# Kernel tuning notes

Measured on AMD Instinct MI355X. Metric: run time of the kernel, lower is better.

## Reference

```python
"""Hybrid streaming-encoder residual block (DEPTH layers, pre-RMSNorm, parallel gated branches).

Each layer: h = RMSNorm(x); one combined input projection of h feeds three parallel branches
  A: chunked softmax attention (8 heads x 128) over a 9-chunk key band (own chunk + 8 previous),
     per-head QK-RMSNorm, learned per-head bias indexed by clipped relative distance;
  B: RWKV-7 time mixing (16 heads x 64): token-shift lerp, data-dependent decay, in-context
     learning rate, vector-valued delta-rule state update, per-head GroupNorm and bonus term;
  C: cross-attention (4 heads x 256) into 256 RMS-normalised memory tokens, QK-RMSNorm.
Every branch output is multiplied by a SiLU gate path of its own width (from the combined
projection), projected to D_MODEL, merged with per-channel sigmoid gates computed from h
(one gate per branch), then one output projection and the residual add.

Inputs: x (BATCH, SEQ, D_MODEL), mem (BATCH, N_MEM, D_MODEL), per-layer weights stacked on a
leading DEPTH axis. Output: (BATCH, SEQ, D_MODEL).
"""
import numpy as np
import jax
import jax.numpy as jnp
from jax import lax

D_MODEL = 2048
BATCH = 8
SEQ = 2048
DEPTH = 1

CHUNK = 64
N_MEM = 256
NORM_EPS = 1e-6
NEG_INF = -1e30

A_HEADS = 8
A_HEAD_DIM = 128
A_WIDTH = A_HEADS * A_HEAD_DIM
A_LEFT_CHUNKS = 8
A_BAND = (A_LEFT_CHUNKS + 1) * CHUNK
REL_CLIP = 128

B_HEADS = 16
B_HEAD_DIM = 64
B_WIDTH = B_HEADS * B_HEAD_DIM
DECAY_LORA = 64
ICLR_LORA = 64
GN_EPS = 64e-5

C_HEADS = 4
C_HEAD_DIM = 256
C_WIDTH = C_HEADS * C_HEAD_DIM

IN_SPLITS = (A_WIDTH,) * 4 + (B_WIDTH,) * 4 + (DECAY_LORA, ICLR_LORA) + (C_WIDTH,) * 2 + (D_MODEL,) * 3
IN_COLS = sum(IN_SPLITS)


def rms_norm(x, g):
    xf = x.astype(jnp.float32)
    y = xf * lax.rsqrt(jnp.mean(xf * xf, axis=-1, keepdims=True) + NORM_EPS)
    return (y * g.astype(jnp.float32)).astype(x.dtype)


def _rel_index():
    r = np.arange(CHUNK)[:, None]
    m = np.arange(A_BAND)[None, :]
    dist = r + A_LEFT_CHUNKS * CHUNK - m
    return np.clip(dist, -REL_CLIP, REL_CLIP) + REL_CLIP


def chunked_band_attention(q, k, v, rel_bias):
    bsz, s, h, dh = q.shape
    n_chunks = s // CHUNK
    pad = A_LEFT_CHUNKS * CHUNK
    kp = jnp.pad(k, ((0, 0), (pad, 0), (0, 0), (0, 0)))
    vp = jnp.pad(v, ((0, 0), (pad, 0), (0, 0), (0, 0)))
    bias = rel_bias[:, _rel_index()].astype(jnp.float32)
    band_pos = jnp.arange(A_BAND) - pad
    scale = dh ** -0.5

    def one_chunk(c):
        start = c * CHUNK
        qc = lax.dynamic_slice_in_dim(q, start, CHUNK, axis=1)
        kc = lax.dynamic_slice_in_dim(kp, start, A_BAND, axis=1)
        vc = lax.dynamic_slice_in_dim(vp, start, A_BAND, axis=1)
        sc = jnp.einsum('bqhd,bkhd->bhqk', qc, kc, preferred_element_type=jnp.float32) * scale + bias
        valid = (start + band_pos) >= 0
        sc = jnp.where(valid[None, None, None, :], sc, NEG_INF)
        p = jax.nn.softmax(sc, axis=-1)
        return jnp.einsum('bhqk,bkhd->bqhd', p.astype(vc.dtype), vc)

    out = lax.map(one_chunk, jnp.arange(n_chunks))
    return jnp.transpose(out, (1, 0, 2, 3, 4)).reshape(bsz, s, h * dh)


def token_shift_lerp(p, mu):
    prev = jnp.pad(p, ((0, 0), (1, 0), (0, 0)))[:, :-1]
    return p + mu * (prev - p)


def rwkv7_scan(r, decay, k, v, a_vec, b_vec):
    bsz, _, h, n = r.shape

    def step(state, inp):
        r_t, w_t, k_t, v_t, a_t, b_t = inp
        sa = jnp.einsum('bhij,bhj->bhi', state, a_t)
        state = state * w_t[:, :, None, :] + sa[..., None] * b_t[:, :, None, :] + v_t[..., None] * k_t[:, :, None, :]
        return state, jnp.einsum('bhij,bhj->bhi', state, r_t)

    xs = tuple(jnp.moveaxis(t, 1, 0) for t in (r, decay, k, v, a_vec, b_vec))
    s0 = jnp.zeros((bsz, h, n, n), jnp.float32)
    _, out = lax.scan(step, s0, xs)
    return jnp.moveaxis(out, 0, 1)


def rwkv7_time_mix(p_r, p_k, p_v, p_wd, p_ad, mu_rkv, mu_w, mu_a, w0, w2, a0, a2, k_k, k_a, r_k, ln_w, ln_b):
    f = lambda t: t.astype(jnp.float32)
    p_r, p_k, p_v, p_wd, p_ad = f(p_r), f(p_k), f(p_v), f(p_wd), f(p_ad)
    bsz, s, _ = p_r.shape
    r = token_shift_lerp(p_r, f(mu_rkv[0]))
    k = token_shift_lerp(p_k, f(mu_rkv[1]))
    v = token_shift_lerp(p_v, f(mu_rkv[2]))
    wd = token_shift_lerp(p_wd, f(mu_w))
    ad = token_shift_lerp(p_ad, f(mu_a))
    w = -jax.nn.softplus(-(f(w0) + jnp.tanh(wd) @ f(w2))) - 0.5
    decay = jnp.exp(-jnp.exp(w))
    a = jax.nn.sigmoid(f(a0) + ad @ f(a2))
    heads = lambda t: t.reshape(bsz, s, B_HEADS, B_HEAD_DIM)
    kk = heads(k * f(k_k))
    kk = kk * lax.rsqrt(jnp.maximum(jnp.sum(kk * kk, axis=-1, keepdims=True), 1e-24))
    k = k * (1.0 + (a - 1.0) * f(k_a))
    rh, kh, vh, ah, dh = heads(r), heads(k), heads(v), heads(a), heads(decay)
    o = rwkv7_scan(rh, dh, kh, vh, -kk, kk * ah)
    mean = jnp.mean(o, axis=-1, keepdims=True)
    var = jnp.mean(jnp.square(o - mean), axis=-1, keepdims=True)
    o = ((o - mean) * lax.rsqrt(var + GN_EPS)).reshape(bsz, s, B_WIDTH) * f(ln_w) + f(ln_b)
    bonus = jnp.sum(rh * kh * f(r_k), axis=-1, keepdims=True) * vh
    return o + bonus.reshape(bsz, s, B_WIDTH)


def memory_cross_attention(q, mk, mv):
    bsz, s, h, dh = q.shape
    sc = jnp.einsum('bshd,bmhd->bhsm', q, mk, preferred_element_type=jnp.float32) * (dh ** -0.5)
    p = jax.nn.softmax(sc, axis=-1)
    out = jnp.einsum('bhsm,bmhd->bshd', p.astype(mv.dtype), mv)
    return out.reshape(bsz, s, h * dh)


def hybrid_layer(x, mem, norm_g, w_in, a_q_g, a_k_g, a_rel_bias, w_up_a,
                 b_mu_rkv, b_mu_w, b_mu_a, b_w0, b_w2, b_a0, b_a2, b_k_k, b_k_a, b_r_k,
                 b_ln_w, b_ln_b, w_up_b, mem_norm_g, w_mem_kv, c_q_g, c_k_g, w_up_c, w_o):
    bsz, s, _ = x.shape
    h = rms_norm(x, norm_g)
    proj = h @ w_in
    offsets = np.cumsum(np.array(IN_SPLITS))[:-1].tolist()
    (aq, ak, av, az, br, bk, bv, bz, bwd, bad, cq, cz, ga, gb, gc) = jnp.split(proj, offsets, axis=-1)

    aq = rms_norm(aq.reshape(bsz, s, A_HEADS, A_HEAD_DIM), a_q_g)
    ak = rms_norm(ak.reshape(bsz, s, A_HEADS, A_HEAD_DIM), a_k_g)
    av = av.reshape(bsz, s, A_HEADS, A_HEAD_DIM)
    ya = chunked_band_attention(aq, ak, av, a_rel_bias) * jax.nn.silu(az)

    yb = rwkv7_time_mix(br, bk, bv, bwd, bad, b_mu_rkv, b_mu_w, b_mu_a, b_w0, b_w2, b_a0, b_a2,
                        b_k_k, b_k_a, b_r_k, b_ln_w, b_ln_b).astype(x.dtype) * jax.nn.silu(bz)

    m = rms_norm(mem, mem_norm_g)
    mk, mv = jnp.split(m @ w_mem_kv, 2, axis=-1)
    mk = rms_norm(mk.reshape(bsz, N_MEM, C_HEADS, C_HEAD_DIM), c_k_g)
    mv = mv.reshape(bsz, N_MEM, C_HEADS, C_HEAD_DIM)
    cq = rms_norm(cq.reshape(bsz, s, C_HEADS, C_HEAD_DIM), c_q_g)
    yc = memory_cross_attention(cq, mk, mv) * jax.nn.silu(cz)

    merged = (jax.nn.sigmoid(ga) * (ya @ w_up_a)
              + jax.nn.sigmoid(gb) * (yb @ w_up_b)
              + jax.nn.sigmoid(gc) * (yc @ w_up_c))
    return x + merged @ w_o


def setup_inputs(seed: int = 0) -> dict:
    key = jax.random.key(seed)
    ks = jax.random.split(key, 32)
    nrm = lambda k, shape, sc: jax.random.normal(k, shape, jnp.float32) * sc
    L = DEPTH
    return {
        "x": nrm(ks[0], (BATCH, SEQ, D_MODEL), 1.0),
        "mem": nrm(ks[1], (BATCH, N_MEM, D_MODEL), 1.0),
        "norm_g": 1.0 + nrm(ks[2], (L, D_MODEL), 0.1),
        "w_in": nrm(ks[3], (L, D_MODEL, IN_COLS), D_MODEL ** -0.5),
        "a_q_g": 1.0 + nrm(ks[4], (L, A_HEAD_DIM), 0.1),
        "a_k_g": 1.0 + nrm(ks[5], (L, A_HEAD_DIM), 0.1),
        "a_rel_bias": nrm(ks[6], (L, A_HEADS, 2 * REL_CLIP + 1), 0.5),
        "w_up_a": nrm(ks[7], (L, A_WIDTH, D_MODEL), A_WIDTH ** -0.5),
        "b_mu_rkv": jax.random.uniform(ks[8], (L, 3, B_WIDTH), jnp.float32),
        "b_mu_w": jax.random.uniform(ks[9], (L, DECAY_LORA), jnp.float32),
        "b_mu_a": jax.random.uniform(ks[10], (L, ICLR_LORA), jnp.float32),
        "b_w0": jax.random.uniform(ks[11], (L, B_WIDTH), jnp.float32, minval=-3.0, maxval=0.5),
        "b_w2": nrm(ks[12], (L, DECAY_LORA, B_WIDTH), 0.1),
        "b_a0": nrm(ks[13], (L, B_WIDTH), 0.5),
        "b_a2": nrm(ks[14], (L, ICLR_LORA, B_WIDTH), 0.1),
        "b_k_k": 0.85 + nrm(ks[15], (L, B_WIDTH), 0.05),
        "b_k_a": 1.0 + nrm(ks[16], (L, B_WIDTH), 0.05),
        "b_r_k": nrm(ks[17], (L, B_HEADS, B_HEAD_DIM), 0.1),
        "b_ln_w": 1.0 + nrm(ks[18], (L, B_WIDTH), 0.1),
        "b_ln_b": nrm(ks[19], (L, B_WIDTH), 0.02),
        "w_up_b": nrm(ks[20], (L, B_WIDTH, D_MODEL), B_WIDTH ** -0.5),
        "mem_norm_g": 1.0 + nrm(ks[21], (L, D_MODEL), 0.1),
        "w_mem_kv": nrm(ks[22], (L, D_MODEL, 2 * C_WIDTH), D_MODEL ** -0.5),
        "c_q_g": 1.0 + nrm(ks[23], (L, C_HEAD_DIM), 0.1),
        "c_k_g": 1.0 + nrm(ks[24], (L, C_HEAD_DIM), 0.1),
        "w_up_c": nrm(ks[25], (L, C_WIDTH, D_MODEL), C_WIDTH ** -0.5),
        "w_o": nrm(ks[26], (L, D_MODEL, D_MODEL), D_MODEL ** -0.5),
    }


def reference(x, mem, norm_g, w_in, a_q_g, a_k_g, a_rel_bias, w_up_a,
              b_mu_rkv, b_mu_w, b_mu_a, b_w0, b_w2, b_a0, b_a2, b_k_k, b_k_a, b_r_k,
              b_ln_w, b_ln_b, w_up_b, mem_norm_g, w_mem_kv, c_q_g, c_k_g, w_up_c, w_o):
    for l in range(DEPTH):
        x = hybrid_layer(x, mem, norm_g[l], w_in[l], a_q_g[l], a_k_g[l], a_rel_bias[l], w_up_a[l],
                         b_mu_rkv[l], b_mu_w[l], b_mu_a[l], b_w0[l], b_w2[l], b_a0[l], b_a2[l],
                         b_k_k[l], b_k_a[l], b_r_k[l], b_ln_w[l], b_ln_b[l], w_up_b[l],
                         mem_norm_g[l], w_mem_kv[l], c_q_g[l], c_k_g[l], w_up_c[l], w_o[l])
    return x
```

## Files before the change

kernel.hip:

```cpp
#include <hip/hip_runtime.h>
#include <hip/hip_cooperative_groups.h>
#include <cstdio>
namespace cg = cooperative_groups;

#define DI __device__ __forceinline__
#define LAS __attribute__((address_space(3)))
typedef unsigned short bf16_t;
typedef short bf16x8 __attribute__((ext_vector_type(8)));
typedef float f32x2 __attribute__((ext_vector_type(2)));
typedef float f32x4 __attribute__((ext_vector_type(4)));
typedef float f32x16 __attribute__((ext_vector_type(16)));
typedef unsigned u32x2 __attribute__((ext_vector_type(2)));
typedef unsigned u32x4 __attribute__((ext_vector_type(4)));
typedef __bf16 bf16v2 __attribute__((ext_vector_type(2)));

constexpr int T_TOK = 16384, DM = 2048, SEQ = 2048, NB = 8, NMEM = 256;
constexpr int INC = 16512;
constexpr int NTHREADS = 512;
constexpr int LDS_BYTES = 139264;

constexpr size_t SZ_WT = (size_t)INC * DM * 2;
constexpr size_t OFF_WT = 0;
constexpr size_t OFF_WMEM = OFF_WT + SZ_WT;
constexpr size_t OFF_WUA = OFF_WMEM + (size_t)2048 * 2048 * 2;
constexpr size_t OFF_WUB = OFF_WUA + (size_t)2048 * 1024 * 2;
constexpr size_t OFF_WUC = OFF_WUB + (size_t)2048 * 1024 * 2;
constexpr size_t OFF_WO = OFF_WUC + (size_t)2048 * 1024 * 2;
constexpr size_t OFF_H = OFF_WO + (size_t)2048 * 2048 * 2;
constexpr size_t OFF_M = OFF_H + (size_t)T_TOK * 2048 * 2;
constexpr size_t OFF_PA = OFF_M + (size_t)2048 * 2048 * 2;
constexpr size_t OFF_PB = OFF_PA + (size_t)T_TOK * 3072 * 2;
constexpr size_t OFF_PL = OFF_PB + (size_t)T_TOK * 4096 * 2;
constexpr size_t OFF_PC = OFF_PL + (size_t)T_TOK * 256 * 2;
constexpr size_t OFF_VT = OFF_PC + (size_t)T_TOK * 2048 * 2;
constexpr size_t OFF_MK = OFF_VT + (size_t)1024 * T_TOK * 2;
constexpr size_t OFF_MVT = OFF_MK + (size_t)2048 * 1024 * 2;
constexpr size_t OFF_CTR = OFF_MVT + (size_t)1024 * 2048 * 2;
constexpr size_t WS_END = OFF_CTR + 256;
constexpr size_t OFF_MERGED = OFF_PA;
constexpr size_t OFF_SCR = OFF_PB;
constexpr size_t SCR_PER_WG = 2 * 131072;
constexpr size_t OFF_YA = 0, OFF_YB = (size_t)T_TOK * 1024 * 2, OFF_YC = 2 * OFF_YB;

struct Params {
    const float* in[27];
    float* out;
    unsigned char* ws;
    int G; int pad;
};
enum { I_X = 0, I_MEM, I_NORMG, I_WIN, I_AQG, I_AKG, I_RELB, I_WUPA, I_MURKV, I_MUW, I_MUA, I_W0, I_W2, I_A0, I_A2, I_KK, I_KA, I_RK, I_LNW, I_LNB, I_WUPB,
       I_MEMG, I_WMEMKV, I_CQG, I_CKG, I_WUPC, I_WO };

DI unsigned pack2(float lo, float hi) { f32x2 v = {lo, hi}; bf16v2 b = __builtin_convertvector(v, bf16v2); return __builtin_bit_cast(unsigned, b); }
DI float bflo(unsigned u) { return __uint_as_float(u << 16); }
DI float bfhi(unsigned u) { return __uint_as_float(u & 0xffff0000u); }
DI float sigmoidf_(float x) { return __builtin_amdgcn_rcpf(1.0f + __expf(-x)); }
DI float siluf_(float x) { return x * sigmoidf_(x); }
DI float wave_sum(float v) {
#pragma unroll
    for (int o = 32; o > 0; o >>= 1) v += __shfl_xor(v, o);
    return v;
}
template <int CTRL> DI float dpp_mov(float x) { return __int_as_float(__builtin_amdgcn_update_dpp(0, __float_as_int(x), CTRL, 0xf, 0xf, false)); }
DI float reduce8(float x) {
    x += dpp_mov<0xB1>(x);
    x += dpp_mov<0x4E>(x);
    x += dpp_mov<0x141>(x);
    return x;
}
DI int crow(int i, int h) { return (i & 3) + 8 * (i >> 2) + 4 * h; }
#define MFMA32(a, b, c) __builtin_amdgcn_mfma_f32_32x32x16_bf16((a), (b), (c), 0, 0, 0)

DI void transpose_tile(const float* __restrict__ src, bf16_t* __restrict__ dst, int R, int C, int tr, int tc, float* lds) {
    const int tid = threadIdx.x;
    const int r = tid >> 3, cs = (tid & 7) * 8;
    const float* sp = src + (size_t)(tr * 64 + r) * C + tc * 64 + cs;
    f32x4 v0 = *(const f32x4*)sp, v1 = *(const f32x4*)(sp + 4);
    float* lp = lds + r * 65 + cs;
    lp[0] = v0[0]; lp[1] = v0[1]; lp[2] = v0[2]; lp[3] = v0[3]; lp[4] = v1[0]; lp[5] = v1[1]; lp[6] = v1[2]; lp[7] = v1[3];
    __syncthreads();
    const int c = tid >> 3, ks = (tid & 7) * 8;
    u32x4 o;
    o[0] = pack2(lds[(ks + 0) * 65 + c], lds[(ks + 1) * 65 + c]);
    o[1] = pack2(lds[(ks + 2) * 65 + c], lds[(ks + 3) * 65 + c]);
    o[2] = pack2(lds[(ks + 4) * 65 + c], lds[(ks + 5) * 65 + c]);
    o[3] = pack2(lds[(ks + 6) * 65 + c], lds[(ks + 7) * 65 + c]);
    *(u32x4*)(dst + (size_t)(tc * 64 + c) * R + tr * 64 + ks) = o;
    __syncthreads();
}
DI void rmsnorm_row2048(const float* __restrict__ x, const float* __restrict__ g, bf16_t* __restrict__ out, int lane) {
    f32x4 v[8]; float ss = 0.f;
#pragma unroll
    for (int i = 0; i < 8; ++i) { v[i] = ((const f32x4*)x)[i * 64 + lane]; ss += v[i][0] * v[i][0] + v[i][1] * v[i][1] + v[i][2] * v[i][2] + v[i][3] * v[i][3]; }
    ss = wave_sum(ss);
    const float rstd = rsqrtf(ss * (1.0f / 2048.0f) + 1e-6f);
#pragma unroll
    for (int i = 0; i < 8; ++i) {
        const f32x4 g4 = ((const f32x4*)g)[i * 64 + lane];
        u32x2 o; o[0] = pack2(v[i][0] * rstd * g4[0], v[i][1] * rstd * g4[1]); o[1] = pack2(v[i][2] * rstd * g4[2], v[i][3] * rstd * g4[3]);
        ((u32x2*)out)[i * 64 + lane] = o;
    }
}
DI void phase0(const Params& p, unsigned char* smem) {
    float* lds = (float*)smem;
    const int G = p.G, c = blockIdx.x;
    if (c == 0 && threadIdx.x == 0) *(unsigned*)(p.ws + OFF_CTR) = 0u;
    constexpr int N_WIN = 32 * 258, N_SQ = 32 * 32, N_UP = 16 * 32;
    constexpr int NTR = N_WIN + N_SQ + 3 * N_UP + N_SQ;
    for (int u = c; u < NTR; u += G) {
        int l = u;
        if (l < N_WIN) { transpose_tile(p.in[I_WIN], (bf16_t*)(p.ws + OFF_WT), 2048, INC, l & 31, l >> 5, lds); continue; }
        l -= N_WIN;
        if (l < N_SQ) { transpose_tile(p.in[I_WMEMKV], (bf16_t*)(p.ws + OFF_WMEM), 2048, 2048, l & 31, l >> 5, lds); continue; }
        l -= N_SQ;
        if (l < 3 * N_UP) {
            const int w = l / N_UP; l -= w * N_UP;
            const float* src = w == 0 ? p.in[I_WUPA] : (w == 1 ? p.in[I_WUPB] : p.in[I_WUPC]);
            bf16_t* dst = (bf16_t*)(p.ws + (w == 0 ? OFF_WUA : (w == 1 ? OFF_WUB : OFF_WUC)));
            transpose_tile(src, dst, 1024, 2048, l & 15, l >> 4, lds); continue;
        }
        l -= 3 * N_UP;
        transpose_tile(p.in[I_WO], (bf16_t*)(p.ws + OFF_WO), 2048, 2048, l & 31, l >> 5, lds);
    }
    const int wid = threadIdx.x >> 6, lane = threadIdx.x & 63;
    for (int rg = c; rg < (T_TOK + 2048) / 8; rg += G) {
        const int row = rg * 8 + wid;
        if (row < T_TOK) rmsnorm_row2048(p.in[I_X] + (size_t)row * 2048, p.in[I_NORMG], (bf16_t*)(p.ws + OFF_H) + (size_t)row * 2048, lane);
        else rmsnorm_row2048(p.in[I_MEM] + (size_t)(row - T_TOK) * 2048, p.in[I_MEMG], (bf16_t*)(p.ws + OFF_M) + (size_t)(row - T_TOK) * 2048, lane);
    }
}

constexpr int BM = 256, BK = 64, HALF = 128, HTB = HALF * BK * 2;
DI int lds_byte(int r, int c) { const int st = (r >> 4) * 2 + (c >> 5), rr = r & 15, cc = c & 31, ob = rr * 64 + cc * 2; return st * 1024 + (ob ^ (((ob >> 9) & 1) << 5)); }
DI void stage_rc(int b, int& R, int& C) { const int st = b / 1024, sb = b % 1024, swz = sb ^ (((sb >> 9) & 1) << 5); R = (st >> 1) * 16 + swz / 64; C = (st & 1) * 32 + (swz % 64) / 2; }

enum { EPI_BF16 = 0, EPI_UP = 1, EPI_GATE = 2, EPI_OUT = 4 };
struct Unit { const char* A; const char* B; char* C; int K; int ldc; int kind; int aux; const float* X; };

DI void epilogue(const f32x4 (&acc)[2][2][4][2], const Unit& u, int wr, int wc, int fr, int fq, int tid, char* scr) {
    if (u.kind == EPI_BF16) {
#pragma unroll
        for (int ai = 0; ai < 2; ++ai)
#pragma unroll
            for (int m = 0; m < 4; ++m) {
                bf16_t* rowp = (bf16_t*)u.C + (size_t)(ai * 128 + wr * 64 + m * 16 + fr) * u.ldc + wc * 32 + 4 * fq;
#pragma unroll
                for (int bj = 0; bj < 2; ++bj)
#pragma unroll
                    for (int n = 0; n < 2; ++n) {
                        const f32x4 a = acc[ai][bj][m][n]; u32x2 o; o[0] = pack2(a[0], a[1]); o[1] = pack2(a[2], a[3]);
                        *(u32x2*)(rowp + bj * 128 + n * 16) = o;
                    }
            }
    } else if (u.kind == EPI_OUT) {
#pragma unroll
        for (int ai = 0; ai < 2; ++ai)
#pragma unroll
            for (int m = 0; m < 4; ++m) {
                const size_t ro = (size_t)(ai * 128 + wr * 64 + m * 16 + fr) * 2048 + wc * 32 + 4 * fq;
#pragma unroll
                for (int bj = 0; bj < 2; ++bj)
#pragma unroll
                    for (int n = 0; n < 2; ++n) {
                        const f32x4 xv = *(const f32x4*)(u.X + ro + bj * 128 + n * 16);
                        *(f32x4*)((float*)u.C + ro + bj * 128 + n * 16) = acc[ai][bj][m][n] + xv;
                    }
            }
    } else if (u.kind == EPI_UP) {
        u32x2* sp = (u32x2*)scr + tid;
#pragma unroll
        for (int ai = 0; ai < 2; ++ai)
#pragma unroll
            for (int m = 0; m < 4; ++m) {
                asm volatile("" : "+v"(sp) : : "memory");
#pragma unroll
                for (int bj = 0; bj < 2; ++bj)
#pragma unroll
                    for (int n = 0; n < 2; ++n) {
                        const f32x4 a = acc[ai][bj][m][n];
                        u32x2 o; o[0] = pack2(a[0], a[1]); o[1] = pack2(a[2], a[3]);
                        sp[(bj * 2 + n) * 512] = o;
                    }
                sp += 4 * 512;
            }
    } else {
        u32x2* sp = (u32x2*)scr + tid;
        const int mode = u.aux;
#pragma unroll
        for (int ai = 0; ai < 2; ++ai)
#pragma unroll
            for (int m = 0; m < 4; ++m) {
                asm volatile("" : "+v"(sp) : : "memory");
                __builtin_amdgcn_sched_barrier(0);
                bf16_t* rowp = (bf16_t*)u.C + (size_t)(ai * 128 + wr * 64 + m * 16 + fr) * u.ldc + wc * 32 + 4 * fq;
#pragma unroll
                for (int bj = 0; bj < 2; ++bj)
#pragma unroll
                    for (int n = 0; n < 2; ++n) {
                        const int idx = (bj * 2 + n) * 512;
                        const u32x2 uu = sp[idx];
                        u32x2 mm = {0u, 0u};
                        if (mode != 0) mm = sp[idx + 16384];
                        const f32x4 a = acc[ai][bj][m][n];
                        const float r0 = bflo(mm[0]) + sigmoidf_(a[0]) * bflo(uu[0]);
                        const float r1 = bfhi(mm[0]) + sigmoidf_(a[1]) * bfhi(uu[0]);
                        const float r2 = bflo(mm[1]) + sigmoidf_(a[2]) * bflo(uu[1]);
                        const float r3 = bfhi(mm[1]) + sigmoidf_(a[3]) * bfhi(uu[1]);
                        u32x2 o; o[0] = pack2(r0, r1); o[1] = pack2(r2, r3);
                        if (mode == 2) *(u32x2*)(rowp + bj * 128 + n * 16) = o; else sp[idx + 16384] = o;
                    }
                sp += 4 * 512;
            }
    }
}

DI bool p1_unit(const Params& p, int L, Unit& u) {
    if (L >= 2688) return false;
    u.K = 2048; u.kind = EPI_BF16; u.aux = 0; u.X = nullptr;
    const char* ws = (const char*)p.ws;
    if (L < 2368) {
        const int gid = L / 296, rem = L - gid * 296, pm = gid * 8 + (rem & 7), ct = rem >> 3;
        int brow, col, ldc; size_t cb;
        if (ct < 8) { brow = ct * 256; cb = OFF_PA; col = ct * 256; ldc = 3072; }
        else if (ct < 12) { brow = 3072 + (ct - 8) * 256; cb = OFF_PA; col = 2048 + (ct - 8) * 256; ldc = 3072; }
        else if (ct < 28) { brow = 4096 + (ct - 12) * 256; cb = OFF_PB; col = (ct - 12) * 256; ldc = 4096; }
        else if (ct == 28) { brow = 8192; cb = OFF_PL; col = 0; ldc = 256; }
        else { brow = 8320 + (ct - 29) * 256; cb = OFF_PC; col = (ct - 29) * 256; ldc = 2048; }
        u.A = ws + OFF_H + (size_t)pm * 256 * 4096; u.B = ws + OFF_WT + (size_t)brow * 4096;
        u.C = (char*)p.ws + cb + ((size_t)pm * 256 * ldc + col) * 2; u.ldc = ldc;
    } else if (L < 2624) {
        const int l = L - 2368, pm = l & 3, pn = l >> 2;
        u.A = ws + OFF_WT + (size_t)(2048 + pm * 256) * 4096; u.B = ws + OFF_H + (size_t)pn * 256 * 4096;
        u.C = (char*)p.ws + OFF_VT + ((size_t)pm * 256 * T_TOK + pn * 256) * 2; u.ldc = T_TOK;
    } else if (L < 2656) {
        const int l = L - 2624, pm = l & 7, pn = l >> 3;
        u.A = ws + OFF_M + (size_t)pm * 256 * 4096; u.B = ws + OFF_WMEM + (size_t)pn * 256 * 4096;
        u.C = (char*)p.ws + OFF_MK + ((size_t)pm * 256 * 1024 + pn * 256) * 2; u.ldc = 1024;
    } else {
        const int l = L - 2656, pm = l & 3, pn = l >> 2;
        u.A = ws + OFF_WMEM + (size_t)(1024 + pm * 256) * 4096; u.B = ws + OFF_M + (size_t)pn * 256 * 4096;
        u.C = (char*)p.ws + OFF_MVT + ((size_t)pm * 256 * 2048 + pn * 256) * 2; u.ldc = 2048;
    }
    return true;
}
DI void tile_pmpn(int tl, int& pm, int& pn) { pm = (tl & 7) + 8 * (tl >> 6); pn = (tl >> 3) & 7; }
DI bool p3_unit(const Params& p, int cp, int ui, Unit& u) {
    const int ti = ui / 6, sub = ui - ti * 6, tl = cp + p.G * ti;
    if (tl >= 512) return false;
    int pm, pn; tile_pmpn(tl, pm, pn);
    const char* ws = (const char*)p.ws; const char* yo = (const char*)p.out;
    u.X = nullptr; u.ldc = 2048;
    u.C = (char*)p.ws + OFF_MERGED + ((size_t)pm * 256 * 2048 + pn * 256) * 2;
    const int x = sub >> 1;
    if ((sub & 1) == 0) {
        u.K = 1024; u.kind = EPI_UP; u.aux = 0;
        u.A = yo + (size_t)x * OFF_YB + (size_t)pm * 256 * 2048;
        u.B = ws + (x == 0 ? OFF_WUA : (x == 1 ? OFF_WUB : OFF_WUC)) + (size_t)pn * 256 * 2048;
    } else {
        u.K = 2048; u.kind = EPI_GATE; u.aux = x;
        u.A = ws + OFF_H + (size_t)pm * 256 * 4096;
        u.B = ws + OFF_WT + (size_t)(10368 + 2048 * x + 256 * pn) * 4096;
    }
    return true;
}
DI bool p4_unit(const Params& p, int cp, int ui, Unit& u) {
    const int tl = cp + p.G * ui;
    if (tl >= 512) return false;
    int pm, pn; tile_pmpn(tl, pm, pn);
    const char* ws = (const char*)p.ws;
    u.K = 2048; u.kind = EPI_OUT; u.aux = 0; u.ldc = 2048;
    u.A = ws + OFF_MERGED + (size_t)pm * 256 * 4096; u.B = ws + OFF_WO + (size_t)pn * 256 * 4096;
    u.C = (char*)(p.out + (size_t)pm * 256 * 2048 + pn * 256);
    u.X = p.in[I_X] + (size_t)pm * 256 * 2048 + pn * 256;
    return true;
}
template <int PH> DI bool get_unit(const Params& p, int cp, int ui, Unit& u) {
    if (PH == 1) return p1_unit(p, ui * p.G + cp, u);
    if (PH == 3) return p3_unit(p, cp, ui, u);
    return p4_unit(p, cp, ui, u);
}

template <int PH>
DI void gemm_phase(LAS unsigned char* lds, const Params& p) {
    int tid = threadIdx.x; asm volatile("" : "+v"(tid));
    const int wid = __builtin_amdgcn_readfirstlane(tid >> 6), lane = tid & 63, wr = wid >> 2, wc = wid & 3, fr = lane & 15, fq = lane >> 4;
    const int c = blockIdx.x, cp = (p.G & 7) == 0 ? (c & 7) * (p.G >> 3) + (c >> 3) : c;
    char* scr = (char*)p.ws + OFF_SCR + (size_t)c * SCR_PER_WG;
    int sR[2], sC[2];
#pragma unroll
    for (int i = 0; i < 2; ++i) stage_rc(tid * 16 + i * 8192, sR[i], sC[i]);
    const unsigned ldsw = (unsigned)wid * 1024u;
    const int aoff = lds_byte(wr * 64 + fr, fq * 8), boff = lds_byte(wc * 32 + fr, fq * 8);
#define G_SA(b, h) (((b) * 2 + (h)) * HTB)
#define G_SB(b, h) ((4 + (b) * 2 + (h)) * HTB)
#define G_STAGE(bufoff, gbase, KK) do { _Pragma("unroll") for (int _i = 0; _i < 2; ++_i) \
        __builtin_amdgcn_global_load_lds((const unsigned*)((gbase) + (size_t)(unsigned)((sR[_i] * (KK) + sC[_i]) * 2)), (LAS unsigned*)(lds + (bufoff) + ldsw + _i * 8192), 16, 0, 0); } while (0)
#define G_LDA(dst, b, h) do { _Pragma("unroll") for (int m = 0; m < 4; ++m) _Pragma("unroll") for (int k = 0; k < 2; ++k) dst[m][k] = *(const LAS bf16x8*)(lds + G_SA(b, h) + aoff + m * 2048 + k * 1024); } while (0)
#define G_LDB(dst, b, h) do { _Pragma("unroll") for (int n = 0; n < 2; ++n) _Pragma("unroll") for (int k = 0; k < 2; ++k) dst[n][k] = *(const LAS bf16x8*)(lds + G_SB(b, h) + boff + n * 2048 + k * 1024); } while (0)
#define G_MMA(ai, bj, At, Bt) do { __builtin_amdgcn_s_setprio(1); _Pragma("unroll") for (int m = 0; m < 4; ++m) _Pragma("unroll") for (int n = 0; n < 2; ++n) _Pragma("unroll") for (int k = 0; k < 2; ++k) \
        acc[ai][bj][m][n] = __builtin_amdgcn_mfma_f32_16x16x32_bf16(Bt[n][k], At[m][k], acc[ai][bj][m][n], 0, 0, 0); __builtin_amdgcn_s_setprio(0); } while (0)
#define G_WAIT_V(n) asm volatile("s_waitcnt vmcnt(" #n ")" ::: "memory")
#define G_WAIT_L(n) asm volatile("s_waitcnt lgkmcnt(" #n ")" ::: "memory")
#define G_BAR __builtin_amdgcn_s_barrier()
#define G_SCHED __builtin_amdgcn_sched_barrier(0)
    Unit cur, nxt; int ui = 0;
    if (!get_unit<PH>(p, cp, 0, cur)) return;
    f32x4 acc[2][2][4][2];
#pragma unroll
    for (int a = 0; a < 2; ++a)
#pragma unroll
        for (int b = 0; b < 2; ++b)
#pragma unroll
            for (int m = 0; m < 4; ++m)
#pragma unroll
                for (int n = 0; n < 2; ++n) acc[a][b][m][n] = (f32x4){0.f, 0.f, 0.f, 0.f};
    bf16x8 At[4][2], B0[2][2], B1[2][2];
    const char* cA = cur.A; const char* cB = cur.B; int Kc = cur.K;
    {
        const size_t hs = (size_t)HALF * Kc * 2;
        G_STAGE(G_SB(0, 0), cB, Kc); G_STAGE(G_SA(0, 0), cA, Kc); G_STAGE(G_SB(0, 1), cB + hs, Kc); G_STAGE(G_SA(0, 1), cA + hs, Kc);
        if (wr == 1) G_BAR;
        G_WAIT_V(4); G_BAR;
        G_STAGE(G_SB(1, 0), cB + 128, Kc); G_STAGE(G_SA(1, 0), cA + 128, Kc); G_STAGE(G_SB(1, 1), cB + hs + 128, Kc);
        G_WAIT_V(6); G_BAR;
    }
    for (;;) {
        const bool has_next = get_unit<PH>(p, cp, ui + 1, nxt);
        const char* nA = has_next ? nxt.A : cA; const char* nB = has_next ? nxt.B : cB; const int Kn = has_next ? nxt.K : Kc;
        const int nt = Kc / BK;
        const size_t hsc = (size_t)HALF * Kc * 2;
        for (int t = 0; t < nt; t += 2) {
            const bool last = (t == nt - 2);
            const char* a1 = cA + (size_t)(t + 1) * 128;
            const int K2 = last ? Kn : Kc;
            const size_t hs2 = (size_t)HALF * K2 * 2;
            const char* a2 = last ? nA : cA + (size_t)(t + 2) * 128; const char* b2 = last ? nB : cB + (size_t)(t + 2) * 128;
            const char* a3 = a2 + 128; const char* b3 = b2 + 128;
            G_LDB(B0, 0, 0); G_SCHED; G_LDA(At, 0, 0); G_STAGE(G_SA(1, 1), a1 + hsc, Kc);
            G_WAIT_L(8); G_BAR; G_WAIT_L(0); G_MMA(0, 0, At, B0); G_BAR; G_SCHED;
            G_LDB(B1, 0, 1); G_STAGE(G_SB(0, 0), b2, K2);
            G_BAR; G_WAIT_L(0); G_MMA(0, 1, At, B1); G_BAR;
            G_LDA(At, 0, 1); G_STAGE(G_SA(0, 0), a2, K2);
            G_BAR; G_WAIT_L(0); G_MMA(1, 0, At, B0); G_BAR; G_SCHED;
            G_STAGE(G_SB(0, 1), b2 + hs2, K2);
            G_WAIT_V(6); G_BAR; G_MMA(1, 1, At, B1); G_BAR;
            G_LDB(B0, 1, 0); G_SCHED; G_LDA(At, 1, 0); G_STAGE(G_SA(0, 1), a2 + hs2, K2);
            G_WAIT_L(8); G_BAR; G_WAIT_L(0); G_MMA(0, 0, At, B0); G_BAR; G_SCHED;
            G_LDB(B1, 1, 1); G_STAGE(G_SB(1, 0), b3, K2);
            G_BAR; G_WAIT_L(0); G_MMA(0, 1, At, B1); G_BAR;
            G_LDA(At, 1, 1); G_STAGE(G_SA(1, 0), a3, K2);
            G_BAR; G_WAIT_L(0); G_MMA(1, 0, At, B0); G_BAR; G_SCHED;
            G_STAGE(G_SB(1, 1), b3 + hs2, K2);
            G_WAIT_V(6); G_BAR; G_MMA(1, 1, At, B1); G_BAR;
        }
        epilogue(acc, cur, wr, wc, fr, fq, tid, scr);
        if (!has_next) break;
#pragma unroll
        for (int a = 0; a < 2; ++a)
#pragma unroll
            for (int b = 0; b < 2; ++b)
#pragma unroll
// ... 311 lines not shown
        for (int s = 0; s < HD / 16; ++s) { if ((s & 3) == 0) __builtin_amdgcn_sched_barrier(0); const bf16x8 a = *(const LAS bf16x8*)(kp + s * 32); const bf16x8 qb = QLDS ? *(const LAS bf16x8*)(qp + s * 32) : Qf[s]; sc = MFMA32(a, qb, sc); }
        float mx = -1e30f;
#pragma unroll
        for (int i = 0; i < 16; ++i) {
            if (BIAS) {
                int dist = qk_delta + mr - (kt * 32 + crow(i, mh));
                dist = dist < -128 ? -128 : (dist > 128 ? 128 : dist);
                sc[i] += *(const LAS float*)(lds + AttnCfg<HD>::BIAS_OFF + (dist + 128) * 4);
            }
            mx = fmaxf(mx, sc[i]);
        }
        mx = fmaxf(mx, __shfl_xor(mx, 32));
        const float m_new = fmaxf(m_run, mx), alpha = __expf(m_run - m_new);
        float ls = 0.f;
#pragma unroll
        for (int i = 0; i < 16; ++i) { const float pv = __expf(sc[i] - m_new); sc[i] = pv; ls += pv; }
        l_run = l_run * alpha + ls; m_run = m_new;
#pragma unroll
        for (int dt = 0; dt < 4; ++dt)
#pragma unroll
            for (int i = 0; i < 16; ++i) O[dt][i] *= alpha;
#pragma unroll
        for (int s2 = 0; s2 < 2; ++s2) {
            u32x4 pk;
#pragma unroll
            for (int j = 0; j < 4; ++j) pk[j] = pack2(sc[8 * s2 + 2 * j], sc[8 * s2 + 2 * j + 1]);
            const bf16x8 pb = __builtin_bit_cast(bf16x8, pk);
#pragma unroll
            for (int dt = 0; dt < 4; ++dt) {
                const LAS unsigned char* vp = lds + AttnCfg<HD>::V_OFF + (dbase + dt * 32 + mr) * AttnCfg<HD>::VSTR + (kt * 32 + 16 * s2 + 4 * mh) * 2;
                const u32x2 lo = *(const LAS u32x2*)vp, hi = *(const LAS u32x2*)(vp + 16);
                const u32x4 va = {lo[0], lo[1], hi[0], hi[1]};
                O[dt] = MFMA32(__builtin_bit_cast(bf16x8, va), pb, O[dt]);
            }
        }
    }
}
DI void attn_store(const f32x16 (&O)[4], float l_run, const bf16_t* zrow, bf16_t* yrow, int mh) {
    const float lt = l_run + __shfl_xor(l_run, 32);
    const float inv = 1.0f / lt;
#pragma unroll
    for (int dt = 0; dt < 4; ++dt)
#pragma unroll
        for (int g = 0; g < 4; ++g) {
            const int d = dt * 32 + 8 * g + 4 * mh;
            const u32x2 zz = *(const u32x2*)(zrow + d);
            u32x2 o;
            o[0] = pack2(O[dt][4 * g] * inv * siluf_(bflo(zz[0])), O[dt][4 * g + 1] * inv * siluf_(bfhi(zz[0])));
            o[1] = pack2(O[dt][4 * g + 2] * inv * siluf_(bflo(zz[1])), O[dt][4 * g + 3] * inv * siluf_(bfhi(zz[1])));
            *(u32x2*)(yrow + d) = o;
        }
}

DI void attnA_item(const Params& p, unsigned char* smem, int item) {
    const int b = item >> 6, head = (item >> 3) & 7, cgp = item & 7;
    int tid = threadIdx.x; asm volatile("" : "+v"(tid));
    const int wid = tid >> 6, lane = tid & 63, mr = lane & 31, mh = lane >> 5;
    LAS unsigned char* lds = (LAS unsigned char*)smem;
    const bf16_t* PA = (const bf16_t*)(p.ws + OFF_PA);
    const bf16_t* VT = (const bf16_t*)(p.ws + OFF_VT);
    bf16_t* YA = (bf16_t*)((char*)p.out + OFF_YA);
    const int cw = cgp * 4 + (wid >> 1), qt = wid & 1;
    const size_t qrow = (size_t)b * SEQ + cw * 64 + qt * 32 + mr;
    if (tid < 257) *(LAS float*)(lds + AttnCfg<128>::BIAS_OFF + tid * 4) = p.in[I_RELB][head * 257 + tid];
    bf16x8 Qf[8];
    attn_load_q<128>(Qf, PA + qrow * 3072 + head * 128, p.in[I_AQG], 0.08838834764831845f, mh);
    f32x16 O[4];
#pragma unroll
    for (int dt = 0; dt < 4; ++dt)
#pragma unroll
        for (int i = 0; i < 16; ++i) O[dt][i] = 0.f;
    float m_run = -1e30f, l_run = 0.f;
    for (int kc = cgp * 4 - 8; kc <= cgp * 4 + 3; ++kc) {
        if (kc < 0) continue;
        __syncthreads();
        attn_load_k<128>(lds, PA + ((size_t)b * SEQ + kc * 64) * 3072 + 1024 + head * 128, 3072, p.in[I_AKG], tid);
        attn_load_v<128>(lds, VT + (size_t)(head * 128) * T_TOK + (size_t)b * SEQ + kc * 64, T_TOK, tid);
        __syncthreads();
        if (kc >= cw - 8 && kc <= cw)
            attn_chunk<128, true, false>(Qf, lds, O, m_run, l_run, lds, 0, mr, mh, (cw - kc) * 64 + qt * 32);
    }
    attn_store(O, l_run, PA + qrow * 3072 + 2048 + head * 128, YA + qrow * 1024 + head * 128, mh);
    __syncthreads();
}
DI void attnC_item(const Params& p, unsigned char* smem, int item) {
    const int b = item >> 6, hc = (item >> 4) & 3, qg = item & 15;
    int tid = threadIdx.x; asm volatile("" : "+v"(tid));
    const int wid = tid >> 6, lane = tid & 63, mr = lane & 31, mh = lane >> 5;
    LAS unsigned char* lds = (LAS unsigned char*)smem;
    const bf16_t* PC = (const bf16_t*)(p.ws + OFF_PC);
    const bf16_t* MK = (const bf16_t*)(p.ws + OFF_MK);
    const bf16_t* MVT = (const bf16_t*)(p.ws + OFF_MVT);
    bf16_t* YC = (bf16_t*)((char*)p.out + OFF_YC);
    const int qt = wid >> 1, dh = wid & 1;
    const size_t qrow = (size_t)b * SEQ + qg * 128 + qt * 32 + mr;
    constexpr int Q_OFF = AttnCfg<256>::V_OFF + 256 * AttnCfg<256>::VSTR;
    __syncthreads();
    {
        bf16x8 Qf[16];
        attn_load_q<256>(Qf, PC + qrow * 2048 + hc * 256, p.in[I_CQG], 0.0625f, mh);
        if (dh == 0) {
#pragma unroll
            for (int s = 0; s < 16; ++s) *(LAS bf16x8*)(lds + Q_OFF + (qt * 32 + mr) * 528 + s * 32 + mh * 16) = Qf[s];
        }
    }
    const LAS unsigned char* qp = lds + Q_OFF + (qt * 32 + mr) * 528 + mh * 16;
    bf16x8 Qd[16];
    f32x16 O[4];
#pragma unroll
    for (int dt = 0; dt < 4; ++dt)
#pragma unroll
        for (int i = 0; i < 16; ++i) O[dt][i] = 0.f;
    float m_run = -1e30f, l_run = 0.f;
    for (int kc = 0; kc < 4; ++kc) {
        __syncthreads();
        attn_load_k<256>(lds, MK + ((size_t)b * NMEM + kc * 64) * 1024 + hc * 256, 1024, p.in[I_CKG], tid);
        attn_load_v<256>(lds, MVT + (size_t)(hc * 256) * 2048 + (size_t)b * NMEM + kc * 64, 2048, tid);
        __syncthreads();
        attn_chunk<256, false, true>(Qd, qp, O, m_run, l_run, lds, dh * 128, mr, mh, 0);
    }
    attn_store(O, l_run, PC + qrow * 2048 + 1024 + hc * 256 + dh * 128, YC + qrow * 1024 + hc * 256 + dh * 128, mh);
    __syncthreads();
}
DI void phase2(const Params& p, unsigned char* smem) {
    const int c = blockIdx.x;
    if (c < 128) scan_item(p, smem, c);
    for (int it = c + p.G; it < 128 && c < 128; it += p.G) scan_item(p, smem, it);
    unsigned* ctr = (unsigned*)(p.ws + OFF_CTR);
    LAS int* sitem = (LAS int*)((LAS unsigned char*)smem + LDS_BYTES - 16);
    auto fetch = [&]() -> int {
        __syncthreads();
        if (threadIdx.x == 0) *sitem = (int)atomicAdd(ctr, 1u);
        __syncthreads();
        return *sitem;
    };
    int item = fetch();
    while (item < 512) { attnA_item(p, smem, item); item = fetch(); }
    while (item < 1024) { attnC_item(p, smem, item - 512); item = fetch(); }
}

__global__ void __launch_bounds__(NTHREADS) hybrid_fwd(Params p) {
    extern __shared__ __attribute__((aligned(16))) unsigned char smem[];
    cg::grid_group grid = cg::this_grid();
#ifndef PHMASK
#define PHMASK 31
#endif
    if (PHMASK & 1) phase0(p, smem);
    grid.sync();
    if (PHMASK & 2) gemm_phase<1>((LAS unsigned char*)smem, p);
    grid.sync();
    if (PHMASK & 4) phase2(p, smem);
    grid.sync();
    if (PHMASK & 8) gemm_phase<3>((LAS unsigned char*)smem, p);
    grid.sync();
    if (PHMASK & 16) gemm_phase<4>((LAS unsigned char*)smem, p);
}

extern "C" void kernel_launch(void* const* d_in, const int* in_sizes, int n_in, void* d_out, int out_size, void* d_ws, size_t ws_size, hipStream_t stream) {
    static int grid_blocks = 0;
    if (grid_blocks == 0) {
        if (n_in != 27 || ws_size < WS_END || out_size != T_TOK * DM) { fprintf(stderr, "kernel_launch: unexpected shapes (n_in %d ws %zu out %d)\n", n_in, ws_size, out_size); grid_blocks = -1; return; }
        int dev = 0, cus = 0, per_cu = 0;
        hipGetDevice(&dev);
        hipDeviceGetAttribute(&cus, hipDeviceAttributeMultiprocessorCount, dev);
        if (hipFuncSetAttribute((const void*)hybrid_fwd, hipFuncAttributeMaxDynamicSharedMemorySize, LDS_BYTES) != hipSuccess) { fprintf(stderr, "kernel_launch: hipFuncSetAttribute failed\n"); grid_blocks = -1; return; }
        if (hipOccupancyMaxActiveBlocksPerMultiprocessor(&per_cu, (const void*)hybrid_fwd, NTHREADS, LDS_BYTES) != hipSuccess || per_cu < 1) { fprintf(stderr, "kernel_launch: occupancy query failed (%d)\n", per_cu); grid_blocks = -1; return; }
        grid_blocks = cus * 1;
    }
    if (grid_blocks < 0) return;
    Params p{};
    for (int i = 0; i < 27; ++i) p.in[i] = (const float*)d_in[i];
    p.out = (float*)d_out; p.ws = (unsigned char*)d_ws; p.G = grid_blocks; p.pad = 0;
    void* args[] = {&p};
    hipError_t e = hipLaunchCooperativeKernel((const void*)hybrid_fwd, dim3(grid_blocks), dim3(NTHREADS), args, LDS_BYTES, stream);
    if (e != hipSuccess) fprintf(stderr, "cooperative launch failed: %s (grid %d)\n", hipGetErrorString(e), grid_blocks);
}
```

Baseline: 2.066 ms.

## Precompute sigmoid-gate GEMM tiles on idle blocks during attention phase

Blocks 128-255 wait until all attention-A items have finished, tracked by a new completion counter. They then run an extra GEMM phase that computes sigmoid gate tiles for the second half of the merge tiles and stores them to a workspace buffer. Phase 3 then gives each block a fixed set of heavy and light units, with the light tiles reusing the precomputed gates through a new fused up-projection-times-gate epilogue. This moves gate work into the tail of phase 2, where blocks would otherwise sit idle, to balance the load before the grid sync. In exchange it hardcodes a 256-CU grid, relocates the merged and scratch buffers, and adds a spin-wait on an atomic counter.

```diff
diff --git a/kernel.hip b/kernel.hip
--- a/kernel.hip
+++ b/kernel.hip
@@ -37,8 +37,9 @@
 constexpr size_t OFF_MVT = OFF_MK + (size_t)2048 * 1024 * 2;
 constexpr size_t OFF_CTR = OFF_MVT + (size_t)1024 * 2048 * 2;
 constexpr size_t WS_END = OFF_CTR + 256;
-constexpr size_t OFF_MERGED = OFF_PA;
-constexpr size_t OFF_SCR = OFF_PB;
+constexpr size_t OFF_MERGED = OFF_PB;
+constexpr size_t OFF_SCR = OFF_PB + (size_t)T_TOK * 2048 * 2;
+constexpr size_t OFF_G = OFF_PA;
 constexpr size_t SCR_PER_WG = 2 * 131072;
 constexpr size_t OFF_YA = 0, OFF_YB = (size_t)T_TOK * 1024 * 2, OFF_YC = 2 * OFF_YB;
 
@@ -104,7 +105,7 @@
 DI void phase0(const Params& p, unsigned char* smem) {
     float* lds = (float*)smem;
     const int G = p.G, c = blockIdx.x;
-    if (c == 0 && threadIdx.x == 0) *(unsigned*)(p.ws + OFF_CTR) = 0u;
+    if (c == 0 && threadIdx.x == 0) { *(unsigned*)(p.ws + OFF_CTR) = 0u; *(unsigned*)(p.ws + OFF_CTR + 64) = 0u; }
     constexpr int N_WIN = 32 * 258, N_SQ = 32 * 32, N_UP = 16 * 32;
     constexpr int NTR = N_WIN + N_SQ + 3 * N_UP + N_SQ;
     for (int u = c; u < NTR; u += G) {
@@ -134,8 +135,8 @@
 DI int lds_byte(int r, int c) { const int st = (r >> 4) * 2 + (c >> 5), rr = r & 15, cc = c & 31, ob = rr * 64 + cc * 2; return st * 1024 + (ob ^ (((ob >> 9) & 1) << 5)); }
 DI void stage_rc(int b, int& R, int& C) { const int st = b / 1024, sb = b % 1024, swz = sb ^ (((sb >> 9) & 1) << 5); R = (st >> 1) * 16 + swz / 64; C = (st & 1) * 32 + (swz % 64) / 2; }
 
-enum { EPI_BF16 = 0, EPI_UP = 1, EPI_GATE = 2, EPI_OUT = 4 };
-struct Unit { const char* A; const char* B; char* C; int K; int ldc; int kind; int aux; const float* X; };
+enum { EPI_BF16 = 0, EPI_UP = 1, EPI_GATE = 2, EPI_SIG = 3, EPI_OUT = 4, EPI_UPG = 5 };
+struct Unit { const char* A; const char* B; char* C; int K; int ldc; int kind; int aux; const float* X; const char* Gp; };
 
 DI void epilogue(const f32x4 (&acc)[2][2][4][2], const Unit& u, int wr, int wc, int fr, int fq, int tid, char* scr) {
     if (u.kind == EPI_BF16) {
@@ -166,8 +167,9 @@
                         *(f32x4*)((float*)u.C + ro + bj * 128 + n * 16) = acc[ai][bj][m][n] + xv;
                     }
             }
-    } else if (u.kind == EPI_UP) {
-        u32x2* sp = (u32x2*)scr + tid;
+    } else if (u.kind == EPI_UP || u.kind == EPI_SIG) {
+        const bool sg = u.kind == EPI_SIG;
+        u32x2* sp = (u32x2*)(sg ? u.C : scr) + tid;
 #pragma unroll
         for (int ai = 0; ai < 2; ++ai)
 #pragma unroll
@@ -177,7 +179,8 @@
                 for (int bj = 0; bj < 2; ++bj)
 #pragma unroll
                     for (int n = 0; n < 2; ++n) {
-                        const f32x4 a = acc[ai][bj][m][n];
+                        f32x4 a = acc[ai][bj][m][n];
+                        if (sg) { a[0] = sigmoidf_(a[0]); a[1] = sigmoidf_(a[1]); a[2] = sigmoidf_(a[2]); a[3] = sigmoidf_(a[3]); }
                         u32x2 o; o[0] = pack2(a[0], a[1]); o[1] = pack2(a[2], a[3]);
                         sp[(bj * 2 + n) * 512] = o;
                     }
@@ -185,12 +188,14 @@
             }
     } else {
         u32x2* sp = (u32x2*)scr + tid;
+        const bool isg = u.kind == EPI_GATE;
+        const u32x2* gp = isg ? (const u32x2*)scr + tid : (const u32x2*)u.Gp + tid;
         const int mode = u.aux;
 #pragma unroll
         for (int ai = 0; ai < 2; ++ai)
 #pragma unroll
             for (int m = 0; m < 4; ++m) {
-                asm volatile("" : "+v"(sp) : : "memory");
+                asm volatile("" : "+v"(sp), "+v"(gp) : : "memory");
                 __builtin_amdgcn_sched_barrier(0);
                 bf16_t* rowp = (bf16_t*)u.C + (size_t)(ai * 128 + wr * 64 + m * 16 + fr) * u.ldc + wc * 32 + 4 * fq;
 #pragma unroll
@@ -198,25 +203,26 @@
 #pragma unroll
                     for (int n = 0; n < 2; ++n) {
                         const int idx = (bj * 2 + n) * 512;
-                        const u32x2 uu = sp[idx];
+                        const u32x2 uu = gp[idx];
                         u32x2 mm = {0u, 0u};
                         if (mode != 0) mm = sp[idx + 16384];
-                        const f32x4 a = acc[ai][bj][m][n];
-                        const float r0 = bflo(mm[0]) + sigmoidf_(a[0]) * bflo(uu[0]);
-                        const float r1 = bfhi(mm[0]) + sigmoidf_(a[1]) * bfhi(uu[0]);
-                        const float r2 = bflo(mm[1]) + sigmoidf_(a[2]) * bflo(uu[1]);
-                        const float r3 = bfhi(mm[1]) + sigmoidf_(a[3]) * bfhi(uu[1]);
+                        f32x4 a = acc[ai][bj][m][n];
+                        if (isg) { a[0] = sigmoidf_(a[0]); a[1] = sigmoidf_(a[1]); a[2] = sigmoidf_(a[2]); a[3] = sigmoidf_(a[3]); }
+                        const float r0 = bflo(mm[0]) + a[0] * bflo(uu[0]);
+                        const float r1 = bfhi(mm[0]) + a[1] * bfhi(uu[0]);
+                        const float r2 = bflo(mm[1]) + a[2] * bflo(uu[1]);
+                        const float r3 = bfhi(mm[1]) + a[3] * bfhi(uu[1]);
                         u32x2 o; o[0] = pack2(r0, r1); o[1] = pack2(r2, r3);
                         if (mode == 2) *(u32x2*)(rowp + bj * 128 + n * 16) = o; else sp[idx + 16384] = o;
                     }
-                sp += 4 * 512;
+                sp += 4 * 512; gp += 4 * 512;
             }
     }
 }
 
 DI bool p1_unit(const Params& p, int L, Unit& u) {
     if (L >= 2688) return false;
-    u.K = 2048; u.kind = EPI_BF16; u.aux = 0; u.X = nullptr;
+    u.K = 2048; u.kind = EPI_BF16; u.aux = 0; u.X = nullptr; u.Gp = nullptr;
     const char* ws = (const char*)p.ws;
     if (L < 2368) {
         const int gid = L / 296, rem = L - gid * 296, pm = gid * 8 + (rem & 7), ct = rem >> 3;
@@ -244,23 +250,40 @@
     return true;
 }
 DI void tile_pmpn(int tl, int& pm, int& pn) { pm = (tl & 7) + 8 * (tl >> 6); pn = (tl >> 3) & 7; }
+constexpr int PG_N = 1;
 DI bool p3_unit(const Params& p, int cp, int ui, Unit& u) {
-    const int ti = ui / 6, sub = ui - ti * 6, tl = cp + p.G * ti;
-    if (tl >= 512) return false;
+    if (ui >= 12 - PG_N) return false;
+    const bool light = ui >= 6;
+    int x, isgate; bool pre = false;
+    if (!light) { x = ui >> 1; isgate = ui & 1; }
+    else { const int li = ui - 6; if (li < PG_N) { x = li; isgate = 0; pre = true; } else { const int r = li - PG_N; x = PG_N + (r >> 1); isgate = r & 1; } }
+    const int tl = light ? 256 + cp : cp;
     int pm, pn; tile_pmpn(tl, pm, pn);
     const char* ws = (const char*)p.ws; const char* yo = (const char*)p.out;
-    u.X = nullptr; u.ldc = 2048;
+    u.X = nullptr; u.ldc = 2048; u.Gp = nullptr;
     u.C = (char*)p.ws + OFF_MERGED + ((size_t)pm * 256 * 2048 + pn * 256) * 2;
-    const int x = sub >> 1;
-    if ((sub & 1) == 0) {
-        u.K = 1024; u.kind = EPI_UP; u.aux = 0;
+    if (!isgate) {
+        u.K = 1024; u.kind = pre ? EPI_UPG : EPI_UP; u.aux = pre ? x : 0;
         u.A = yo + (size_t)x * OFF_YB + (size_t)pm * 256 * 2048;
         u.B = ws + (x == 0 ? OFF_WUA : (x == 1 ? OFF_WUB : OFF_WUC)) + (size_t)pn * 256 * 2048;
+        if (pre) u.Gp = ws + OFF_G + (size_t)(cp * 3 + x) * 131072;
     } else {
         u.K = 2048; u.kind = EPI_GATE; u.aux = x;
         u.A = ws + OFF_H + (size_t)pm * 256 * 4096;
         u.B = ws + OFF_WT + (size_t)(10368 + 2048 * x + 256 * pn) * 4096;
     }
+    return true;
+}
+DI bool pg_unit(const Params& p, int ui, Unit& u) {
+    if (ui >= 2 * PG_N) return false;
+    const int lt = 2 * ((int)blockIdx.x - 128) + ui / PG_N, x = ui % PG_N;
+    int pm, pn; tile_pmpn(256 + lt, pm, pn);
+    const char* ws = (const char*)p.ws;
+    u.X = nullptr; u.ldc = 0; u.Gp = nullptr; u.aux = 0;
+    u.K = 2048; u.kind = EPI_SIG;
+    u.A = ws + OFF_H + (size_t)pm * 256 * 4096;
+    u.B = ws + OFF_WT + (size_t)(10368 + 2048 * x + 256 * pn) * 4096;
+    u.C = (char*)p.ws + OFF_G + (size_t)(lt * 3 + x) * 131072;
     return true;
 }
 DI bool p4_unit(const Params& p, int cp, int ui, Unit& u) {
@@ -268,7 +291,7 @@
     if (tl >= 512) return false;
     int pm, pn; tile_pmpn(tl, pm, pn);
     const char* ws = (const char*)p.ws;
-    u.K = 2048; u.kind = EPI_OUT; u.aux = 0; u.ldc = 2048;
+    u.K = 2048; u.kind = EPI_OUT; u.aux = 0; u.ldc = 2048; u.Gp = nullptr;
     u.A = ws + OFF_MERGED + (size_t)pm * 256 * 4096; u.B = ws + OFF_WO + (size_t)pn * 256 * 4096;
     u.C = (char*)(p.out + (size_t)pm * 256 * 2048 + pn * 256);
     u.X = p.in[I_X] + (size_t)pm * 256 * 2048 + pn * 256;
@@ -277,6 +300,7 @@
 template <int PH> DI bool get_unit(const Params& p, int cp, int ui, Unit& u) {
     if (PH == 1) return p1_unit(p, ui * p.G + cp, u);
     if (PH == 3) return p3_unit(p, cp, ui, u);
+    if (PH == 5) return pg_unit(p, ui, u);
     return p4_unit(p, cp, ui, u);
 }
 
@@ -754,6 +778,7 @@
     }
     attn_store(O, l_run, PA + qrow * 3072 + 2048 + head * 128, YA + qrow * 1024 + head * 128, mh);
     __syncthreads();
+    if (tid == 0) __hip_atomic_fetch_add((unsigned*)(p.ws + OFF_CTR + 64), 1u, __ATOMIC_RELAXED, __HIP_MEMORY_SCOPE_AGENT);
 }
 DI void attnC_item(const Params& p, unsigned char* smem, int item) {
     const int b = item >> 6, hc = (item >> 4) & 3, qg = item & 15;
@@ -809,6 +834,11 @@
     int item = fetch();
     while (item < 512) { attnA_item(p, smem, item); item = fetch(); }
     while (item < 1024) { attnC_item(p, smem, item - 512); item = fetch(); }
+    if (blockIdx.x >= 128 && p.G == 256) {
+        if (threadIdx.x == 0) { while (__hip_atomic_load((unsigned*)(p.ws + OFF_CTR + 64), __ATOMIC_RELAXED, __HIP_MEMORY_SCOPE_AGENT) < 512u) __builtin_amdgcn_s_sleep(8); }
+        __syncthreads();
+        gemm_phase<5>((LAS unsigned char*)smem, p);
+    }
 }
 
 __global__ void __launch_bounds__(NTHREADS) hybrid_fwd(Params p) {
@@ -838,6 +868,7 @@
         if (hipFuncSetAttribute((const void*)hybrid_fwd, hipFuncAttributeMaxDynamicSharedMemorySize, LDS_BYTES) != hipSuccess) { fprintf(stderr, "kernel_launch: hipFuncSetAttribute failed\n"); grid_blocks = -1; return; }
         if (hipOccupancyMaxActiveBlocksPerMultiprocessor(&per_cu, (const void*)hybrid_fwd, NTHREADS, LDS_BYTES) != hipSuccess || per_cu < 1) { fprintf(stderr, "kernel_launch: occupancy query failed (%d)\n", per_cu); grid_blocks = -1; return; }
         grid_blocks = cus * 1;
+        if (grid_blocks != 256) { fprintf(stderr, "kernel_launch: built for 256 CUs, found %d\n", cus); grid_blocks = -1; return; }
     }
     if (grid_blocks < 0) return;
     Params p{};
```

New measurement: 2.029 ms. No clear change (-1.8%).
